# Kernel tuning notes

Hardware: AMD Instinct MI355X
Metric: run time of the kernel (lower is better)

## Reference

```python
import math
import jax, jax.numpy as jnp
from jax import lax


D_MODEL = 1024
BATCH = 4
SEQ = 8192
DEPTH = 2

A_HEADS = 4
A_HEAD_DIM = 64
A_V_DIM = 2 * A_HEAD_DIM
A_WIDTH = A_HEADS * A_V_DIM
A_COLS = 3 * A_WIDTH
R_HEAD = 64
R_WIDTH = D_MODEL - A_WIDTH
R_HEADS = R_WIDTH // R_HEAD
N_DIR = 2
DECAY_LORA = 64
ICL_LORA = 64
GATE_LORA = 128
R_COLS = 3 * R_WIDTH + N_DIR * (DECAY_LORA + ICL_LORA) + GATE_LORA
R_SPLITS = (R_WIDTH, 2 * R_WIDTH, 3 * R_WIDTH,
            3 * R_WIDTH + N_DIR * DECAY_LORA,
            3 * R_WIDTH + N_DIR * (DECAY_LORA + ICL_LORA))
IN_COLS = A_COLS + R_COLS
D_FF = 4 * D_MODEL
ROPE_THETA = 10000.0
Q_BLOCK = 128
NORM_EPS = 1e-6
SUBLN_EPS = 1e-5
GN_EPS = 64e-5
N_MOD = 6


def rmsnorm(x, g, eps=NORM_EPS):
    x32 = x.astype(jnp.float32)
    y = x32 * lax.rsqrt(jnp.mean(x32 * x32, axis=-1, keepdims=True) + eps)
    return (y * g.astype(jnp.float32)).astype(x.dtype)


def rope_tables(seq, dim):
    inv = 1.0 / (ROPE_THETA ** (jnp.arange(0, dim, 2, dtype=jnp.float32) / dim))
    ang = jnp.arange(seq, dtype=jnp.float32)[:, None] * inv[None, :]
    return jnp.cos(ang), jnp.sin(ang)


def apply_rope(t, cos, sin):
    t32 = t.astype(jnp.float32)
    half = t.shape[-1] // 2
    t1, t2 = t32[..., :half], t32[..., half:]
    c = cos[None, :, None, None, :]
    s = sin[None, :, None, None, :]
    return jnp.concatenate([t1 * c - t2 * s, t1 * s + t2 * c], axis=-1).astype(t.dtype)


def diff_attention(zq, zk, zv, lam_q1, lam_k1, lam_q2, lam_k2, subln_w, lam_init):
    f32 = jnp.float32
    B, S, _ = zq.shape
    q = zq.reshape(B, S, A_HEADS, 2, A_HEAD_DIM)
    k = zk.reshape(B, S, A_HEADS, 2, A_HEAD_DIM)
    v = zv.reshape(B, S, A_HEADS, A_V_DIM)
    cos, sin = rope_tables(S, A_HEAD_DIM)
    q = apply_rope(q, cos, sin)
    k = apply_rope(k, cos, sin)
    lam = (jnp.exp(jnp.sum(lam_q1.astype(f32) * lam_k1.astype(f32)))
           - jnp.exp(jnp.sum(lam_q2.astype(f32) * lam_k2.astype(f32))) + lam_init)
    n_blocks = S // Q_BLOCK
    qb = q.reshape(B, n_blocks, Q_BLOCK, A_HEADS, 2, A_HEAD_DIM).swapaxes(0, 1)
    scale = A_HEAD_DIM ** -0.5

    def block(q_blk):
        s = jnp.einsum('bqhcd,bkhcd->bhcqk', q_blk, k).astype(f32) * scale
        p = jax.nn.softmax(s, axis=-1)
        w = p[:, :, 0] - lam * p[:, :, 1]
        return jnp.einsum('bhqk,bkhe->bqhe', w.astype(v.dtype), v)

    o = lax.map(block, qb)
    o = o.swapaxes(0, 1).reshape(B, S, A_HEADS, A_V_DIM).astype(f32)
    o = o * lax.rsqrt(jnp.mean(o * o, axis=-1, keepdims=True) + SUBLN_EPS)
    o = o * subln_w.astype(f32) * (1.0 - lam_init)
    return o.reshape(B, S, A_WIDTH).astype(zq.dtype)


def centred_shift_mix(z, mu):
    zp = jnp.pad(z, ((0, 0), (1, 1), (0, 0)))
    nb = 0.5 * (zp[:, :-2] + zp[:, 2:])
    return z + mu.astype(z.dtype) * (nb - z)


def rwkv7_step(state, inp):
    r_t, w_t, k_t, v_t, kk_t, a_t = inp
    sa = jnp.einsum('dbhvk,dbhk->dbhv', state, kk_t)
    state = (state * w_t[..., None, :]
             - sa[..., :, None] * (kk_t * a_t)[..., None, :]
             + v_t[..., :, None] * k_t[..., None, :])
    y = jnp.einsum('dbhvk,dbhk->dbhv', state, r_t)
    return state, y


def rwkv7_bidirectional(z, mu, w0, w2, a0, a2, g2, k_k, k_a, r_k, lnx_w, lnx_b):
    f32 = jnp.float32
    B, S, _ = z.shape
    z = centred_shift_mix(z, mu)
    r, k, v, zd, za, zg = jnp.split(z.astype(f32), R_SPLITS, axis=-1)
    zd = zd.reshape(B, S, N_DIR, DECAY_LORA)
    za = za.reshape(B, S, N_DIR, ICL_LORA)
    wl = w0.astype(f32) + jnp.einsum('bsdr,drc->bsdc', jnp.tanh(zd), w2.astype(f32))
    wl = -jax.nn.softplus(-wl) - 0.5
    decay = jnp.exp(-jnp.exp(wl))
    a = jax.nn.sigmoid(a0.astype(f32) + jnp.einsum('bsdr,drc->bsdc', za, a2.astype(f32)))
    g = jnp.einsum('bsr,rc->bsc', jax.nn.sigmoid(zg), g2.astype(f32))
    heads = lambda t: t.reshape(t.shape[:-1] + (R_HEADS, R_HEAD))
    kk = heads(k * k_k.astype(f32))
    kk = kk / jnp.maximum(jnp.sqrt(jnp.sum(kk * kk, axis=-1, keepdims=True)), 1e-12)
    kd = k[:, :, None, :] * (1.0 + (a - 1.0) * k_a.astype(f32))
    rh, vh = heads(r), heads(v)
    decay_h, a_h, kd_h = heads(decay), heads(a), heads(kd)

    def dir_shared(t):
        return jnp.stack([t, jnp.flip(t, 1)], 0).transpose(2, 0, 1, 3, 4)

    def dir_own(t):
        return jnp.stack([t[:, :, 0], jnp.flip(t[:, :, 1], 1)], 0).transpose(2, 0, 1, 3, 4)

    xs = (dir_shared(rh), dir_own(decay_h), dir_own(kd_h),
          dir_shared(vh), dir_shared(kk), dir_own(a_h))
    state0 = jnp.zeros((N_DIR, B, R_HEADS, R_HEAD, R_HEAD), f32)
    _, ys = lax.scan(rwkv7_step, state0, xs)
    y = (ys[:, 0] + jnp.flip(ys[:, 1], 0)).transpose(1, 0, 2, 3)
    mean = jnp.mean(y, axis=-1, keepdims=True)
    var = jnp.mean(jnp.square(y - mean), axis=-1, keepdims=True)
    y = ((y - mean) * lax.rsqrt(var + GN_EPS)).reshape(B, S, R_WIDTH)
    y = y * lnx_w.astype(f32) + lnx_b.astype(f32)
    bonus = jnp.sum(rh[:, :, None] * kd_h * r_k.astype(f32), axis=-1, keepdims=True) * vh[:, :, None]
    y = y + jnp.sum(bonus, axis=2).reshape(B, S, R_WIDTH)
    return (y * g).astype(z.dtype)


def setup_inputs(seed: int = 0) -> dict:
    key = jax.random.key(seed)
    ks = iter(jax.random.split(key, 32))
    L, D, f32 = DEPTH, D_MODEL, jnp.float32

    def nrm(shape, scale):
        return jax.random.normal(next(ks), shape, f32) * scale

    x = nrm((BATCH, SEQ, D), 1.0)
    c = nrm((BATCH, D), 1.0)
    w_ada = nrm((L, D, N_MOD * D), 0.5 * D ** -0.5)
    b_ada = nrm((L, N_MOD * D), 0.02)
    norm1 = 1.0 + nrm((L, D), 0.02)
    norm2 = 1.0 + nrm((L, D), 0.02)
    w_in = nrm((L, D, IN_COLS), D ** -0.5)
    w_out = nrm((L, D, D), D ** -0.5)
    lam_q1 = nrm((L, A_HEAD_DIM), 0.1)
    lam_k1 = nrm((L, A_HEAD_DIM), 0.1)
    lam_q2 = nrm((L, A_HEAD_DIM), 0.1)
    lam_k2 = nrm((L, A_HEAD_DIM), 0.1)
    subln_w = 1.0 + nrm((L, A_V_DIM), 0.02)
    tshift_mu = jax.random.uniform(next(ks), (L, R_COLS), f32)
    ramp = (jnp.arange(R_WIDTH, dtype=f32) / (R_WIDTH - 1)) ** 0.9
    decay_w0 = (-6.0 + 5.0 * ramp + 0.5)[None, None, :] + nrm((L, N_DIR, R_WIDTH), 0.3)
    decay_w2 = nrm((L, N_DIR, DECAY_LORA, R_WIDTH), 0.5 * DECAY_LORA ** -0.5)
    icl_a0 = nrm((L, N_DIR, R_WIDTH), 0.3)
    icl_a2 = nrm((L, N_DIR, ICL_LORA, R_WIDTH), ICL_LORA ** -0.5)
    gate_g2 = nrm((L, GATE_LORA, R_WIDTH), GATE_LORA ** -0.5)
    k_k = 0.85 + nrm((L, R_WIDTH), 0.05)
    k_a = 1.0 + nrm((L, R_WIDTH), 0.05)
    r_k = nrm((L, R_HEADS, R_HEAD), 0.1)
    lnx_w = 1.0 + nrm((L, R_WIDTH), 0.02)
    lnx_b = nrm((L, R_WIDTH), 0.02)
    w_up = nrm((L, D, D_FF), D ** -0.5)
    w_down = nrm((L, D_FF, D), D_FF ** -0.5)
    norm_f = 1.0 + nrm((D,), 0.02)
    return {'x': x, 'c': c, 'w_ada': w_ada, 'b_ada': b_ada, 'norm1': norm1, 'norm2': norm2,
            'w_in': w_in, 'w_out': w_out, 'lam_q1': lam_q1, 'lam_k1': lam_k1,
            'lam_q2': lam_q2, 'lam_k2': lam_k2, 'subln_w': subln_w, 'tshift_mu': tshift_mu,
            'decay_w0': decay_w0, 'decay_w2': decay_w2, 'icl_a0': icl_a0, 'icl_a2': icl_a2,
            'gate_g2': gate_g2, 'k_k': k_k, 'k_a': k_a, 'r_k': r_k, 'lnx_w': lnx_w,
            'lnx_b': lnx_b, 'w_up': w_up, 'w_down': w_down, 'norm_f': norm_f}


def reference(x, c, w_ada, b_ada, norm1, norm2, w_in, w_out, lam_q1, lam_k1, lam_q2, lam_k2,
              subln_w, tshift_mu, decay_w0, decay_w2, icl_a0, icl_a2, gate_g2, k_k, k_a, r_k,
              lnx_w, lnx_b, w_up, w_down, norm_f):
    for l in range(DEPTH):
        lam_init = 0.8 - 0.6 * math.exp(-0.3 * l)
        mod = jax.nn.silu(c) @ w_ada[l] + b_ada[l]
        sh1, sc1, gt1, sh2, sc2, gt2 = [m[:, None, :] for m in jnp.split(mod, N_MOD, axis=-1)]
        h = rmsnorm(x, norm1[l]) * (1.0 + sc1) + sh1
        proj = jnp.einsum('bsd,dc->bsc', h, w_in[l])
        zq = proj[..., :A_WIDTH]
        zk = proj[..., A_WIDTH:2 * A_WIDTH]
        zv = proj[..., 2 * A_WIDTH:A_COLS]
        zr = proj[..., A_COLS:]
        att = diff_attention(zq, zk, zv, lam_q1[l], lam_k1[l], lam_q2[l], lam_k2[l],
                             subln_w[l], lam_init)
        rec = rwkv7_bidirectional(zr, tshift_mu[l], decay_w0[l], decay_w2[l], icl_a0[l],
                                  icl_a2[l], gate_g2[l], k_k[l], k_a[l], r_k[l],
                                  lnx_w[l], lnx_b[l])
        mix = jnp.einsum('bsd,de->bse', jnp.concatenate([att, rec], axis=-1), w_out[l])
        x = x + gt1 * mix
        h = rmsnorm(x, norm2[l]) * (1.0 + sc2) + sh2
        u = jnp.square(jax.nn.relu(jnp.einsum('bsd,df->bsf', h, w_up[l])))
        x = x + gt2 * jnp.einsum('bsf,fd->bsd', u, w_down[l])
    return rmsnorm(x, norm_f)
```

## Files before the change

### kernel.hip

```cpp
#include <hip/hip_runtime.h>
#include <hip/hip_bf16.h>
#include <hip/hip_cooperative_groups.h>
#include <cstdio>
#include <cmath>
namespace cg = cooperative_groups;

#define DEVI __device__ __forceinline__
using bf16 = __hip_bfloat16;
typedef short bf16x8 __attribute__((ext_vector_type(8)));
typedef short s16x4 __attribute__((ext_vector_type(4)));
typedef float f32x16 __attribute__((ext_vector_type(16)));
typedef float f32x4 __attribute__((ext_vector_type(4)));
typedef unsigned u32x4 __attribute__((ext_vector_type(4)));
typedef unsigned u32x2 __attribute__((ext_vector_type(2)));

constexpr int NTOK = 32768, SEQ = 8192, DM = 1024, LDP = 3456, DFF = 4096;
constexpr int NTHR = 512;
constexpr size_t MiB = 1024 * 1024;
constexpr size_t OFF_WT_IN = 0;
constexpr size_t OFF_WT_OUT = OFF_WT_IN + (size_t)3456 * 1024 * 2;
constexpr size_t OFF_WT_UP = OFF_WT_OUT + (size_t)1024 * 1024 * 2;
constexpr size_t OFF_WT_DOWN = OFF_WT_UP + (size_t)4096 * 1024 * 2;
constexpr size_t OFF_W2T = OFF_WT_DOWN + (size_t)4096 * 1024 * 2;
constexpr size_t OFF_A2T = OFF_W2T + (size_t)2 * 512 * 64 * 2;
constexpr size_t OFF_G2T = OFF_A2T + (size_t)2 * 512 * 64 * 2;
constexpr size_t OFF_U = 26 * MiB;
constexpr size_t OFF_ZL = OFF_U + 216 * MiB;
constexpr size_t OFF_H = OFF_U + 256 * MiB;
constexpr size_t OFF_OMW = OFF_H + 64 * MiB;
// ... 18 lines not shown
  asm volatile("s_waitcnt vmcnt(0) lgkmcnt(0)" ::: "memory");
  __syncthreads();
  target += gridDim.x;
  if (threadIdx.x == 0) {
    __builtin_amdgcn_fence(__ATOMIC_RELEASE, "agent");
    asm volatile("s_waitcnt vmcnt(0)" ::: "memory");
    __hip_atomic_fetch_add(bar, 1u, __ATOMIC_RELAXED, __HIP_MEMORY_SCOPE_AGENT);
    while (__hip_atomic_load(bar, __ATOMIC_RELAXED, __HIP_MEMORY_SCOPE_AGENT) < target) __builtin_amdgcn_s_sleep(2);
    __builtin_amdgcn_fence(__ATOMIC_ACQUIRE, "agent");
    asm volatile("s_waitcnt vmcnt(0)" ::: "memory");
  }
  __syncthreads();
}
#define GSYNC() grid_barrier(gbar, gtarget)
struct Params;
DEVI char* ws_launder(char* w) { asm volatile("" : "+v"(w)); return w; }
#define WSV(p) ws_launder((p).ws)
DEVI int tid_opaque() { int t = threadIdx.x; asm volatile("" : "+v"(t)); return t; }
DEVI int crow(int r, int hi) { return (r & 3) + 8 * (r >> 2) + 4 * hi; }
DEVI unsigned cvtpk(float lo, float hi) {
  unsigned r; asm volatile("v_cvt_pk_bf16_f32 %0, %1, %2" : "=v"(r) : "v"(lo), "v"(hi)); return r;
}
DEVI unsigned short f2bf(float x) { return (unsigned short)(cvtpk(x, 0.f) & 0xffffu); }
DEVI float bf2f(unsigned short u) { return __uint_as_float(((unsigned)u) << 16); }
DEVI float bflo(unsigned u) { return __uint_as_float(u << 16); }
DEVI float bfhi(unsigned u) { return __uint_as_float(u & 0xffff0000u); }
template <int CTRL> DEVI float dppf(float x) {
  return __builtin_bit_cast(float, __builtin_amdgcn_mov_dpp(__builtin_bit_cast(int, x), CTRL, 0xf, 0xf, true));
}
DEVI float red8(float x) { x += dppf<0xB1>(x); x += dppf<0x4E>(x); x += dppf<0x141>(x); return x; }
DEVI float red16(float x) { x = red8(x); x += dppf<0x128>(x); return x; }
// ... 54 lines not shown
    tile[k * 65 + n + 0] = v[0]; tile[k * 65 + n + 1] = v[1]; tile[k * 65 + n + 2] = v[2]; tile[k * 65 + n + 3] = v[3];
  }
  __syncthreads();
  {
    const int n = tid >> 3, kc = (tid & 7) * 8; float f[8];
#pragma unroll
    for (int j = 0; j < 8; ++j) f[j] = tile[(kc + j) * 65 + n];
    *(u32x4*)&dst[(size_t)(n0 + n) * lddst + k0 + kc] = pack8(f);
  }
  __syncthreads();
}
DEVI void phase_conv(const Params& p, int l, char* lds) {
  float* tile = (float*)lds;
  for (int it = blockIdx.x; it < 3216; it += gridDim.x) {
    const float* src; bf16* dst; int K, N, t = it;
    char* wsb = p.ws; asm volatile("" : "+v"(wsb));
    if (t < 864) { src = p.w_in + (size_t)l * 1024 * 3456; dst = (bf16*)(wsb + OFF_WT_IN); K = 1024; N = 3456; }
    else if ((t -= 864) < 256) { src = p.w_out + (size_t)l * 1024 * 1024; dst = (bf16*)(wsb + OFF_WT_OUT); K = 1024; N = 1024; }
    else if ((t -= 256) < 1024) { src = p.w_up + (size_t)l * 1024 * 4096; dst = (bf16*)(wsb + OFF_WT_UP); K = 1024; N = 4096; }
    else if ((t -= 1024) < 1024) { src = p.w_down + (size_t)l * 4096 * 1024; dst = (bf16*)(wsb + OFF_WT_DOWN); K = 4096; N = 1024; }
    else if ((t -= 1024) < 16) { const int d = t >> 3; t &= 7; src = p.decay_w2 + (size_t)(l * 2 + d) * 64 * 512; dst = (bf16*)(wsb + OFF_W2T) + d * 512 * 64; K = 64; N = 512; }
    else if ((t -= 16) < 16) { const int d = t >> 3; t &= 7; src = p.icl_a2 + (size_t)(l * 2 + d) * 64 * 512; dst = (bf16*)(wsb + OFF_A2T) + d * 512 * 64; K = 64; N = 512; }
    else { t -= 16; src = p.gate_g2 + (size_t)l * 128 * 512; dst = (bf16*)(wsb + OFF_G2T); K = 128; N = 512; }
    const int nt = N / 64; const int kt = t / nt, ntile = t % nt;
    conv_tile(src, N, dst, K, kt * 64, ntile * 64, tile);
  }
}

DEVI void phase_norm(const float* __restrict__ xin, const float* __restrict__ g, const float* __restrict__ modl, int shoff, int scoff,
                     bf16* __restrict__ H) {
  const int tid = tid_opaque(), w = tid >> 6, lane = tid & 63;
// ... 159 lines not shown
  char* V_lds = lds; char* K_lds = lds + 2 * SHM_V;
  float* wsl = (float*)(lds + 2 * SHM_V + 2 * SHM_K) + wid * 64; float* li_l = wsl; float* al_l = wsl + 32;
  const size_t rowQ = (size_t)b * SEQ + (size_t)qb * 128 + wq * 32;
  const bf16* Kh = PJ + (size_t)b * SEQ * LDP + 512 + h * 128;
  float m1 = -1e30f, l1 = 0; f32x16 o1[4] = {}; bf16x8 qr[4];
  { const bf16* Qw = PJ + (rowQ + r32) * LDP + h * 128 + cmp * 64 + hi * 8;
#pragma unroll
    for (int d0 = 0; d0 < 4; ++d0) qr[d0] = *(const bf16x8*)(Qw + d0 * 16); }
  const int sr = tid >> 4, sc = (tid & 15) * 8, vst0 = v_st(sr, sc), vst1 = v_st(32 + sr, sc);
  const int vb0 = (int)(uintptr_t)V_lds + v_rd_base(lane);
  int kof0[4], kof1[4];
#pragma unroll
  for (int d0 = 0; d0 < 4; ++d0) { const int cb = ((cmp * 4 + d0) * 16 + hi * 8) * 2; kof0[d0] = KSWZ(r32, cb); kof1[d0] = KSWZ(32 + r32, cb); }
  bf16x8 vs0, vs1, ks0, ks1;
  const bf16* kpA = Kh + (size_t)sr * LDP + sc; const bf16* kpB = kpA + (size_t)32 * LDP;
  asm volatile("" : "+v"(kpA), "+v"(kpB));
#define SLOAD() do { vs0 = *(const bf16x8*)(kpA + 512); vs1 = *(const bf16x8*)(kpB + 512); ks0 = *(const bf16x8*)(kpA); ks1 = *(const bf16x8*)(kpB); \
    kpA += (size_t)64 * LDP; kpB += (size_t)64 * LDP; } while (0)
#define SWRITE(bb) do { *(bf16x8*)(V_lds + (bb) * SHM_V + vst0) = vs0; *(bf16x8*)(V_lds + (bb) * SHM_V + vst1) = vs1; const int kc = sc * 2; \
    *(bf16x8*)(K_lds + (bb) * SHM_K + KSWZ(sr, kc)) = ks0; *(bf16x8*)(K_lds + (bb) * SHM_K + KSWZ(32 + sr, kc)) = ks1; } while (0)
#define RESC(a, o) do { if (__any((a) < 1.f)) { if (hi == 0) al_l[r32] = (a); asm volatile("s_waitcnt lgkmcnt(0)" ::: "memory"); \
    _Pragma("unroll") for (int d = 0; d < 4; ++d) _Pragma("unroll") for (int r = 0; r < 16; ++r) o[d][r] *= al_l[crow(r, hi)]; } } while (0)
  constexpr int NT = SEQ / 64;
  SLOAD(); SWRITE(0); __syncthreads();
  for (int j = 0; j < NT; ++j) {
    if (j + 1 < NT) SLOAD();
    const char* Kb = K_lds + (j & 1) * SHM_K; const int vb = vb0 + (j & 1) * SHM_V;
    f32x16 p0 = {}, p1 = {}; float mn, al; bf16x8 pa0, pa1, pa2, pa3;
#pragma unroll
    for (int d0 = 0; d0 < 4; ++d0) {
      const bf16x8 b0 = *reinterpret_cast<const bf16x8*>(Kb + kof0[d0]);
// ... 25 lines not shown
      for (int r = 0; r < 16; ++r) X[(d * 16 + r) * 64] = o1[d][r];
  }
  __syncthreads();
  if (cmp == 0 && do_store) {
    float sw[4];
#pragma unroll
    for (int d = 0; d < 4; ++d) sw[d] = subw[d * 32 + r32] * one_m_li;
    bf16* Ow = PJ + (rowQ + 4 * hi) * LDP + h * 128 + r32;
#pragma unroll
    for (int r = 0; r < 16; ++r) {
      float s = 0;
#pragma unroll
      for (int d = 0; d < 4; ++d) { const float v = o1[d][r] - X[(d * 16 + r) * 64]; o1[d][r] = v; s += v * v; }
      s = red16(s); s += __shfl_xor(s, 16);
      const float rs = rsqrtf(s * (1.f / 128.f) + 1e-5f);
      bf16* orp = Ow + (size_t)((r & 3) + 8 * (r >> 2)) * LDP; asm volatile("" : "+v"(orp));
#pragma unroll
      for (int d = 0; d < 4; ++d) *(unsigned short*)&orp[d * 32] = f2bf(o1[d][r] * rs * sw[d]);
    }
  }
  __syncthreads();
}

DEVI void shiftmix8(const bf16* __restrict__ PJ, size_t R, int pos, int col, const float* __restrict__ mu, float* z) {
  float zc[8], zp[8], zn[8];
  unpack8(*(const u32x4*)&PJ[R * LDP + col], zc);
  if (pos > 0) unpack8(*(const u32x4*)&PJ[(R - 1) * LDP + col], zp); else { for (int j = 0; j < 8; ++j) zp[j] = 0.f; }
  if (pos < SEQ - 1) unpack8(*(const u32x4*)&PJ[(R + 1) * LDP + col], zn); else { for (int j = 0; j < 8; ++j) zn[j] = 0.f; }
#pragma unroll
  for (int j = 0; j < 8; ++j) z[j] = zc[j] + mu[j] * (0.5f * (zp[j] + zn[j]) - zc[j]);
}
DEVI void phase_zl(const Params& p, int l) {
  const bf16* PJ = (const bf16*)(WSV(p) + OFF_U); bf16* ZL = (bf16*)(WSV(p) + OFF_ZL);
  const float* mu = p.tshift_mu + (size_t)l * 1920 + 1536;
  for (int idx = blockIdx.x * NTHR + tid_opaque(); idx < NTOK * 48; idx += gridDim.x * NTHR) {
    const int R = idx / 48, ch = idx % 48, j0 = ch * 8, pos = R & (SEQ - 1);
    float m8[8], z[8];
#pragma unroll
    for (int j = 0; j < 8; ++j) m8[j] = mu[j0 + j];
    shiftmix8(PJ, R, pos, 3072 + j0, m8, z);
    if (j0 < 128) { for (int j = 0; j < 8; ++j) z[j] = tanhf(z[j]); }
    else if (j0 >= 256) { for (int j = 0; j < 8; ++j) z[j] = sigmoidf_(z[j]); }
    *(u32x4*)&ZL[(size_t)R * 384 + j0] = pack8(z);
  }
}

constexpr int SC_T = 16;
constexpr int SC_DIR = 5 * SC_T * 64 + SC_T * 8;
constexpr int SC_BUF = 2 * SC_DIR;
constexpr int SC_SY = 2 * SC_BUF;
struct ScRaw { u32x2 c0, c1, c2, p0, p1, p2, n0, n1, n2, au, om; };
#define SC_BAR() asm volatile("s_waitcnt lgkmcnt(0)\n\ts_barrier" ::: "memory")
DEVI void phase_scan(const Params& p, int l, char* lds) {
  const bf16* PJ = (const bf16*)(WSV(p) + OFF_U);
  const bf16* Aa = (const bf16*)(WSV(p) + OFF_A);
  const _Float16* OM = (const _Float16*)(WSV(p) + OFF_OMW);
  _Float16* YH = (_Float16*)(WSV(p) + OFF_H);
  float* L = (float*)lds;
  const int tid = tid_opaque(), wid = tid >> 6, lane = tid & 63, l16 = lane & 15;
  const bool producer = wid >= 4;
  const int stid = tid & 255;
  const int wdir = (wid >> 1) & 1, rowl = (wid & 1) * 4 + (lane >> 4);
  const int si = stid >> 4, sn = (stid & 15) * 4;
  constexpr int NCH = SEQ / SC_T;
  for (int it = blockIdx.x; it < 256; it += gridDim.x) {
    const int q8 = it & 7, h = (it >> 3) & 7, b = it >> 6;
    const int cbase = h * 64 + sn;
    float mur[4], muk[4], muv[4], kk4[4], ka4[4];
#pragma unroll
    for (int j = 0; j < 4; ++j) {
      mur[j] = p.tshift_mu[l * 1920 + cbase + j]; muk[j] = p.tshift_mu[l * 1920 + 512 + cbase + j]; muv[j] = p.tshift_mu[l * 1920 + 1024 + cbase + j];
      kk4[j] = p.k_k[l * 512 + cbase + j]; ka4[j] = p.k_a[l * 512 + cbase + j];
    }
    float S0 = 0.f, S1 = 0.f, S2 = 0.f, S3 = 0.f;
    ScRaw xa0, xb0, xa1, xb1;
#define SC_LOAD(chk_, d_, RW) do { const int s = (chk_) * SC_T + si; const int pos = (d_) ? (SEQ - 1 - s) : s; const size_t R = (size_t)b * SEQ + pos; \
      const bf16* base = PJ + R * LDP + 1536 + cbase; const u32x2 z2 = {0u, 0u}; \
      RW.c0 = *(const u32x2*)(base); RW.c1 = *(const u32x2*)(base + 512); RW.c2 = *(const u32x2*)(base + 1024); \
      RW.p0 = z2; RW.p1 = z2; RW.p2 = z2; RW.n0 = z2; RW.n1 = z2; RW.n2 = z2; \
      if (pos > 0) { RW.p0 = *(const u32x2*)(base - LDP); RW.p1 = *(const u32x2*)(base - LDP + 512); RW.p2 = *(const u32x2*)(base - LDP + 1024); } \
      if (pos < SEQ - 1) { RW.n0 = *(const u32x2*)(base + LDP); RW.n1 = *(const u32x2*)(base + LDP + 512); RW.n2 = *(const u32x2*)(base + LDP + 1024); } \
      RW.au = *(const u32x2*)&Aa[(R * 2 + (d_)) * 512 + cbase]; RW.om = *(const u32x2*)&OM[(R * 2 + (d_)) * 512 + cbase]; } while (0)
#define SC_MIX(dst, c, pp, nn, mu) do { float zc_[4] = {bflo(c[0]), bfhi(c[0]), bflo(c[1]), bfhi(c[1])}; float zp_[4] = {bflo(pp[0]), bfhi(pp[0]), bflo(pp[1]), bfhi(pp[1])}; \
    float zn_[4] = {bflo(nn[0]), bfhi(nn[0]), bflo(nn[1]), bfhi(nn[1])}; _Pragma("unroll") for (int j = 0; j < 4; ++j) dst[j] = zc_[j] + mu[j] * (0.5f * (zp_[j] + zn_[j]) - zc_[j]); } while (0)
#define SC_PROC(buf_, d_, RW) do { float* sd = L + (buf_) * SC_BUF + (d_) * SC_DIR; float rc[4], kc[4], vc[4]; \
      SC_MIX(rc, RW.c0, RW.p0, RW.n0, mur); SC_MIX(kc, RW.c1, RW.p1, RW.n1, muk); SC_MIX(vc, RW.c2, RW.p2, RW.n2, muv); \
      const float a4[4] = {bflo(RW.au[0]), bfhi(RW.au[0]), bflo(RW.au[1]), bfhi(RW.au[1])}; \
      typedef _Float16 h4 __attribute__((ext_vector_type(4))); const h4 om = __builtin_bit_cast(h4, RW.om); \
      float kq[4], ssq = 0.f; \
      _Pragma("unroll") for (int j = 0; j < 4; ++j) { kq[j] = kc[j] * kk4[j]; ssq += kq[j] * kq[j]; } \
      ssq = red16(ssq); \
      const float inv = 1.f / fmaxf(sqrtf(ssq), 1e-12f); \
      f32x4 w4, k4, b4, kd4, r4; \
      _Pragma("unroll") for (int j = 0; j < 4; ++j) { const float kap = kq[j] * inv; \
        w4[j] = 1.f - (float)om[j]; k4[j] = kap; b4[j] = kap * a4[j]; kd4[j] = kc[j] * (1.f + (a4[j] - 1.f) * ka4[j]); r4[j] = rc[j]; } \
      const int o = si * 64 + sn; \
      *(f32x4*)&sd[o] = w4; *(f32x4*)&sd[SC_T * 64 + o] = k4; *(f32x4*)&sd[2 * SC_T * 64 + o] = b4; \
      *(f32x4*)&sd[3 * SC_T * 64 + o] = kd4; *(f32x4*)&sd[4 * SC_T * 64 + o] = r4; \
      if ((sn >> 3) == q8) { f32x4 v4 = {vc[0], vc[1], vc[2], vc[3]}; *(f32x4*)&sd[5 * SC_T * 64 + si * 8 + (sn & 7)] = v4; } } while (0)
#define SC_WRITEOUT(chk_) do { const int e = stid >> 7, u = stid & 127, i = u >> 3, rl = u & 7; const float* sy = L + SC_SY + ((chk_) & 1) * (2 * SC_T * 8) + e * (SC_T * 8); \
      const int s = (chk_) * SC_T + i; const int pos = e ? (SEQ - 1 - s) : s; \
      YH[((size_t)e * NTOK + (size_t)b * SEQ + pos) * 512 + h * 64 + q8 * 8 + rl] = (_Float16)(sy[i * 8 + rl] * 0.0625f); } while (0)
    if (producer) {
      SC_LOAD(0, 0, xa0); SC_LOAD(0, 1, xb0); SC_PROC(0, 0, xa0); SC_PROC(0, 1, xb0);
      SC_LOAD(1, 0, xa0); SC_LOAD(1, 1, xb0); SC_LOAD(2, 0, xa1); SC_LOAD(2, 1, xb1);
      SC_BAR();
#pragma unroll 1
      for (int chk = 0; chk < NCH; chk += 2) {
        if (chk + 1 < NCH) { SC_PROC(1, 0, xa0); SC_PROC(1, 1, xb0); }
        if (chk + 3 < NCH) { SC_LOAD(chk + 3, 0, xa0); SC_LOAD(chk + 3, 1, xb0); }
        if (chk > 0) SC_WRITEOUT(chk - 1);
        SC_BAR();
        if (chk + 2 < NCH) { SC_PROC(0, 0, xa1); SC_PROC(0, 1, xb1); }
        if (chk + 4 < NCH) { SC_LOAD(chk + 4, 0, xa1); SC_LOAD(chk + 4, 1, xb1); }
        SC_WRITEOUT(chk);
        SC_BAR();
      }
      SC_WRITEOUT(NCH - 1);
    } else {
      SC_BAR();
      __builtin_amdgcn_s_setprio(3);
#pragma unroll 1
      for (int chk = 0; chk < NCH; ++chk) {
        const float* cw = L + (chk & 1) * SC_BUF + wdir * SC_DIR;
        float* sy = L + SC_SY + (chk & 1) * (2 * SC_T * 8) + wdir * (SC_T * 8);
        const float* cl = cw + l16 * 4; const float* cv = cw + 5 * SC_T * 64 + rowl;
        f32x4 w4 = *(const f32x4*)&cl[0], k4 = *(const f32x4*)&cl[SC_T * 64], b4 = *(const f32x4*)&cl[2 * SC_T * 64],
              kd4 = *(const f32x4*)&cl[3 * SC_T * 64], r4 = *(const f32x4*)&cl[4 * SC_T * 64];
        float vv = cv[0], ykeep = 0.f;
#pragma unroll 4
        for (int i = 0; i < SC_T; ++i) {
          f32x4 w4n = w4, k4n = k4, b4n = b4, kd4n = kd4, r4n = r4; float vvn = vv;
          if (i + 1 < SC_T) {
            const int o = (i + 1) * 64;
            w4n = *(const f32x4*)&cl[o]; k4n = *(const f32x4*)&cl[SC_T * 64 + o]; b4n = *(const f32x4*)&cl[2 * SC_T * 64 + o];
            kd4n = *(const f32x4*)&cl[3 * SC_T * 64 + o]; r4n = *(const f32x4*)&cl[4 * SC_T * 64 + o]; vvn = cv[(i + 1) * 8];
          }
          float sa = S0 * k4[0] + S1 * k4[1] + S2 * k4[2] + S3 * k4[3];
          sa = red16(sa);
          S0 = S0 * w4[0] + (vv * kd4[0] - sa * b4[0]);
          S1 = S1 * w4[1] + (vv * kd4[1] - sa * b4[1]);
          S2 = S2 * w4[2] + (vv * kd4[2] - sa * b4[2]);
          S3 = S3 * w4[3] + (vv * kd4[3] - sa * b4[3]);
          float y = S0 * r4[0] + S1 * r4[1] + S2 * r4[2] + S3 * r4[3];
          y = red16(y);
          ykeep = (l16 == i) ? y : ykeep;
          w4 = w4n; k4 = k4n; b4 = b4n; kd4 = kd4n; r4 = r4n; vv = vvn;
          __builtin_amdgcn_sched_barrier(0);
        }
        sy[l16 * 8 + rowl] = ykeep;
        SC_BAR();
      }
      __builtin_amdgcn_s_setprio(0);
    }
    __syncthreads();
#undef SC_LOAD
#undef SC_PROC
#undef SC_MIX
#undef SC_WRITEOUT
  }
}

DEVI void phase_post(const Params& p, int l) {
  bf16* PJ = (bf16*)(WSV(p) + OFF_U);
  const bf16* Aa = (const bf16*)(WSV(p) + OFF_A);
  const bf16* G = (const bf16*)(WSV(p) + OFF_G);
  const _Float16* YH = (const _Float16*)(WSV(p) + OFF_H);
  const int tid = tid_opaque(), wid = tid >> 6, lane = tid & 63, c0 = lane * 8;
  float mur[8], muk[8], muv[8], ka[8], rk[8], lw[8], lb[8];
#pragma unroll
  for (int j = 0; j < 8; ++j) {
    mur[j] = p.tshift_mu[l * 1920 + c0 + j]; muk[j] = p.tshift_mu[l * 1920 + 512 + c0 + j]; muv[j] = p.tshift_mu[l * 1920 + 1024 + c0 + j];
    ka[j] = p.k_a[l * 512 + c0 + j]; rk[j] = p.r_k[l * 512 + c0 + j]; lw[j] = p.lnx_w[l * 512 + c0 + j]; lb[j] = p.lnx_b[l * 512 + c0 + j];
  }
  for (int R = blockIdx.x * 8 + wid; R < NTOK; R += gridDim.x * 8) {
    const int pos = R & (SEQ - 1);
    float y[8];
    { typedef _Float16 h8 __attribute__((ext_vector_type(8)));
      const h8 yf = *(const h8*)&YH[(size_t)R * 512 + c0], yb = *(const h8*)&YH[((size_t)NTOK + R) * 512 + c0];
#pragma unroll
      for (int j = 0; j < 8; ++j) y[j] = ((float)yf[j] + (float)yb[j]) * 16.f; }
    float s1 = 0;
#pragma unroll
    for (int j = 0; j < 8; ++j) s1 += y[j];
    const float mean = red8(s1) * (1.f / 64.f);
    float s2 = 0;
#pragma unroll
    for (int j = 0; j < 8; ++j) { y[j] -= mean; s2 += y[j] * y[j]; }
    const float rstd = rsqrtf(red8(s2) * (1.f / 64.f) + 64e-5f);
    float rr[8], kk[8], vv[8], a0[8], a1[8], g8[8];
    shiftmix8(PJ, R, pos, 1536 + c0, mur, rr);
    shiftmix8(PJ, R, pos, 2048 + c0, muk, kk);
    shiftmix8(PJ, R, pos, 2560 + c0, muv, vv);
    unpack8(*(const u32x4*)&Aa[((size_t)R * 2 + 0) * 512 + c0], a0);
    unpack8(*(const u32x4*)&Aa[((size_t)R * 2 + 1) * 512 + c0], a1);
    unpack8(*(const u32x4*)&G[(size_t)R * 512 + c0], g8);
#ifdef NAIVE_G
    { const bf16* ZLp = (const bf16*)(WSV(p) + OFF_ZL) + (size_t)R * 384 + 256; const float* g2 = p.gate_g2 + (size_t)l * 128 * 512 + c0;
      for (int j = 0; j < 8; ++j) g8[j] = 0.f;
      for (int k = 0; k < 128; ++k) { const float sv = bf2f(*(const unsigned short*)&ZLp[k]);
        for (int j = 0; j < 8; ++j) g8[j] += sv * g2[(size_t)k * 512 + j]; } }
#endif
#ifdef NAIVE_G2T
    { const bf16* ZLp = (const bf16*)(WSV(p) + OFF_ZL) + (size_t)R * 384 + 256; const bf16* g2t = (const bf16*)(WSV(p) + OFF_G2T) + (size_t)c0 * 128;
      for (int j = 0; j < 8; ++j) g8[j] = 0.f;
      for (int k = 0; k < 128; ++k) { const float sv = bf2f(*(const unsigned short*)&ZLp[k]);
        for (int j = 0; j < 8; ++j) g8[j] += sv * bf2f(*(const unsigned short*)&g2t[(size_t)j * 128 + k]); } }
#endif
// ... 54 lines not shown
#define cosT ((const float*)(WSV(p) + OFF_COS))
#define sinT ((const float*)(WSV(p) + OFF_SIN))
__global__ void __launch_bounds__(NTHR) fwd_megakernel(Params p) {
  extern __shared__ __attribute__((aligned(16))) char lds[];
  cg::grid_group grid = cg::this_grid();
  const int nb = gridDim.x, bid = blockIdx.x;
  unsigned* gbar = (unsigned*)(p.ws + OFF_BAR); unsigned gtarget = 0;
  grid.sync();
  phase_mod(p, lds);
  phase_rope(p);
  phase_conv(p, 0, lds);
  GSYNC();

  for (int l = 0; l < 2; ++l) {
    const float* xin = (l == 0) ? p.x : p.out;
    const float* modl = MODP + (size_t)l * 4 * 6144; asm volatile("" : "+v"(modl));
    if (l > 0) phase_conv(p, l, lds);
    phase_norm(xin, p.norm1 + l * DM, modl, 0, 1024, H);
    GSYNC();
#ifdef REP_G1
    for (int rep = 0; rep < 2; ++rep)
#endif
    for (int it = bid; it < 128 * 14; it += nb) {
      const int mt = it / 14, nt = it % 14;
      gemm_tile(H, DM, WT_IN, DM, DM, mt * 256, nt * 256, lds,
        [&](f32x16& c0, f32x16& c1, f32x16& c2, f32x16& c3, int m, int nw, int hi) {
          if (nw >= LDP) return;
          bf16* dst = PJ + (size_t)m * LDP + nw + 4 * hi;
          if (nw < 1024) {
            const int pos = m & (SEQ - 1);
            const float* ct = cosT + pos * 32 + 4 * hi; const float* st = sinT + pos * 32 + 4 * hi;
// ... 58 lines not shown
      else if (g < 4) { Ap = ZL + 128 + d * 64; Bp = A2T + d * 512 * 64; ldb = 64; KK = 64; }
      else { Ap = ZL + 256; Bp = G2T; ldb = 128; KK = 128; }
      const float* w0 = p.decay_w0 + (size_t)(l * 2 + d) * 512; const float* a0 = p.icl_a0 + (size_t)(l * 2 + d) * 512;
      gemm_tile(Ap, 384, Bp, ldb, KK, mt * 256, nt * 256, lds,
        [&](f32x16& c0, f32x16& c1, f32x16& c2, f32x16& c3, int m, int nw, int hi) {
          auto tile_ = [&](const f32x16& c, const int j) {
#pragma unroll
            for (int gq = 0; gq < 4; ++gq) {
              const int col = nw + 32 * j + 8 * gq + 4 * hi;
              float o[4];
              if (g < 2) {
                const f32x4 w0c = *(const f32x4*)&w0[col];
#pragma unroll
                for (int e = 0; e < 4; ++e) {
                  const float nx = -(c[4 * gq + e] + w0c[e]);
                  const float sp = fmaxf(nx, 0.f) + log1pf(expf(-fabsf(nx)));
                  const float ee = expf(-sp - 0.5f);
                  o[e] = -expm1f(-ee);
                }
                typedef _Float16 h4 __attribute__((ext_vector_type(4)));
                h4 hv = {(_Float16)o[0], (_Float16)o[1], (_Float16)o[2], (_Float16)o[3]};
                *(h4*)&OMW[((size_t)m * 2 + d) * 512 + col] = hv;
              } else if (g < 4) {
                const f32x4 a0c = *(const f32x4*)&a0[col];
#pragma unroll
                for (int e = 0; e < 4; ++e) o[e] = 1.f / (1.f + expf(-(c[4 * gq + e] + a0c[e])));
                *(u32x2*)&AA[((size_t)m * 2 + d) * 512 + col] = pk4(o[0], o[1], o[2], o[3]);
              } else {
                *(u32x2*)&GG[(size_t)m * 512 + col] = pk4(c[4 * gq], c[4 * gq + 1], c[4 * gq + 2], c[4 * gq + 3]);
              }
            }
                    };
          tile_(c0, 0); tile_(c1, 1); tile_(c2, 2); tile_(c3, 3);

        });
    }
    GSYNC();
#ifndef SKIP_SCAN
    phase_scan(p, l, lds);
#ifdef REP_SCAN
    phase_scan(p, l, lds);
#endif
#endif
    GSYNC();
#ifndef SKIP_POST
    phase_post(p, l);
#endif
    GSYNC();
    for (int it = bid; it < 128 * 4; it += nb) {
      const int mt = it >> 2, nt = it & 3;
      gemm_tile(PJ, LDP, WT_OUT, DM, DM, mt * 256, nt * 256, lds,
        [&](f32x16& c0, f32x16& c1, f32x16& c2, f32x16& c3, int m, int nw, int hi) {
          const int b = m >> 13; const float* gt = modl + b * 6144 + 2048 + nw + 4 * hi;
          const float* xi = xin + (size_t)m * DM + nw + 4 * hi; float* xo = p.out + (size_t)m * DM + nw + 4 * hi;
          auto tile_ = [&](const f32x16& c, const int j) {
#pragma unroll
            for (int g = 0; g < 4; ++g) {
// ... 80 lines not shown
```

Baseline: 8.590 ms.

## Precompute token-shift mix in separate phase, streamline scan inner loop and fast math

Adds a grid-wide phase that computes the bidirectional token-shift mix once and writes mixed r/k back into the projection buffer and v into a separate buffer. The scan and post phases then load only current rows instead of neighbours, which cuts redundant loads and math. The scan recurrence is rewritten with packed two-wide float ops and a per-step partial output store reduced later. Fast exp/log intrinsics replace precise ones in decay/ICL epilogues, and pointers are laundered as global address space. The cost is an extra grid barrier and an extra pass over memory for the mix phase, plus some loss of precision from the fast intrinsics.

```diff
diff --git a/kernel.hip b/kernel.hip
--- a/kernel.hip
+++ b/kernel.hip
@@ -13,6 +13,7 @@
 typedef float f32x4 __attribute__((ext_vector_type(4)));
 typedef unsigned u32x4 __attribute__((ext_vector_type(4)));
 typedef unsigned u32x2 __attribute__((ext_vector_type(2)));
+typedef float f32x2 __attribute__((ext_vector_type(2)));
 
 constexpr int NTOK = 32768, SEQ = 8192, DM = 1024, LDP = 3456, DFF = 4096;
 constexpr int NTHR = 512;
@@ -61,7 +62,9 @@
 }
 #define GSYNC() grid_barrier(gbar, gtarget)
 struct Params;
-DEVI char* ws_launder(char* w) { asm volatile("" : "+v"(w)); return w; }
+#define GAS __attribute__((address_space(1)))
+template <class T> DEVI T* launder(T* q) { unsigned long long u = (unsigned long long)q; asm volatile("" : "+v"(u)); return (T*)(GAS T*)u; }
+DEVI char* ws_launder(char* w) { return launder(w); }
 #define WSV(p) ws_launder((p).ws)
 DEVI int tid_opaque() { int t = threadIdx.x; asm volatile("" : "+v"(t)); return t; }
 DEVI int crow(int r, int hi) { return (r & 3) + 8 * (r >> 2) + 4 * hi; }
@@ -146,7 +149,7 @@
   float* tile = (float*)lds;
   for (int it = blockIdx.x; it < 3216; it += gridDim.x) {
     const float* src; bf16* dst; int K, N, t = it;
-    char* wsb = p.ws; asm volatile("" : "+v"(wsb));
+    char* wsb = launder(p.ws);
     if (t < 864) { src = p.w_in + (size_t)l * 1024 * 3456; dst = (bf16*)(wsb + OFF_WT_IN); K = 1024; N = 3456; }
     else if ((t -= 864) < 256) { src = p.w_out + (size_t)l * 1024 * 1024; dst = (bf16*)(wsb + OFF_WT_OUT); K = 1024; N = 1024; }
     else if ((t -= 256) < 1024) { src = p.w_up + (size_t)l * 1024 * 4096; dst = (bf16*)(wsb + OFF_WT_UP); K = 1024; N = 4096; }
@@ -336,7 +339,7 @@
   for (int d0 = 0; d0 < 4; ++d0) { const int cb = ((cmp * 4 + d0) * 16 + hi * 8) * 2; kof0[d0] = KSWZ(r32, cb); kof1[d0] = KSWZ(32 + r32, cb); }
   bf16x8 vs0, vs1, ks0, ks1;
   const bf16* kpA = Kh + (size_t)sr * LDP + sc; const bf16* kpB = kpA + (size_t)32 * LDP;
-  asm volatile("" : "+v"(kpA), "+v"(kpB));
+  kpA = launder(kpA); kpB = launder(kpB);
 #define SLOAD() do { vs0 = *(const bf16x8*)(kpA + 512); vs1 = *(const bf16x8*)(kpB + 512); ks0 = *(const bf16x8*)(kpA); ks1 = *(const bf16x8*)(kpB); \
     kpA += (size_t)64 * LDP; kpB += (size_t)64 * LDP; } while (0)
 #define SWRITE(bb) do { *(bf16x8*)(V_lds + (bb) * SHM_V + vst0) = vs0; *(bf16x8*)(V_lds + (bb) * SHM_V + vst1) = vs1; const int kc = sc * 2; \
@@ -392,7 +395,7 @@
       for (int d = 0; d < 4; ++d) { const float v = o1[d][r] - X[(d * 16 + r) * 64]; o1[d][r] = v; s += v * v; }
       s = red16(s); s += __shfl_xor(s, 16);
       const float rs = rsqrtf(s * (1.f / 128.f) + 1e-5f);
-      bf16* orp = Ow + (size_t)((r & 3) + 8 * (r >> 2)) * LDP; asm volatile("" : "+v"(orp));
+      bf16* orp = launder(Ow + (size_t)((r & 3) + 8 * (r >> 2)) * LDP);
 #pragma unroll
       for (int d = 0; d < 4; ++d) *(unsigned short*)&orp[d * 32] = f2bf(o1[d][r] * rs * sw[d]);
     }
@@ -423,17 +426,33 @@
   }
 }
 
+DEVI void phase_mix(const Params& p, int l) {
+  bf16* PJm = (bf16*)(WSV(p) + OFF_U); bf16* VV = (bf16*)(WSV(p) + OFF_ZL);
+  const float* mu = p.tshift_mu + (size_t)l * 1920;
+  for (int idx = blockIdx.x * NTHR + tid_opaque(); idx < NTOK * 192; idx += gridDim.x * NTHR) {
+    const int R = idx / 192, col = (idx % 192) * 8, pos = R & (SEQ - 1);
+    float m8[8], z[8];
+#pragma unroll
+    for (int j = 0; j < 8; ++j) m8[j] = mu[col + j];
+    shiftmix8(PJm, R, pos, 1536 + col, m8, z);
+    if (col < 1024) *(u32x4*)&PJm[(size_t)R * LDP + 512 + col] = pack8(z);
+    else *(u32x4*)&VV[(size_t)R * 512 + (col - 1024)] = pack8(z);
+  }
+}
+
 constexpr int SC_T = 16;
 constexpr int SC_DIR = 5 * SC_T * 64 + SC_T * 8;
 constexpr int SC_BUF = 2 * SC_DIR;
 constexpr int SC_SY = 2 * SC_BUF;
-struct ScRaw { u32x2 c0, c1, c2, p0, p1, p2, n0, n1, n2, au, om; };
+struct ScRaw { u32x2 c0, c1, c2, au, om; };
 #define SC_BAR() asm volatile("s_waitcnt lgkmcnt(0)\n\ts_barrier" ::: "memory")
+template <int MODE>
 DEVI void phase_scan(const Params& p, int l, char* lds) {
   const bf16* PJ = (const bf16*)(WSV(p) + OFF_U);
   const bf16* Aa = (const bf16*)(WSV(p) + OFF_A);
   const _Float16* OM = (const _Float16*)(WSV(p) + OFF_OMW);
   _Float16* YH = (_Float16*)(WSV(p) + OFF_H);
+  const bf16* VV = (const bf16*)(WSV(p) + OFF_ZL);
   float* L = (float*)lds;
   const int tid = tid_opaque(), wid = tid >> 6, lane = tid & 63, l16 = lane & 15;
   const bool producer = wid >= 4;
@@ -444,54 +463,55 @@
   for (int it = blockIdx.x; it < 256; it += gridDim.x) {
     const int q8 = it & 7, h = (it >> 3) & 7, b = it >> 6;
     const int cbase = h * 64 + sn;
-    float mur[4], muk[4], muv[4], kk4[4], ka4[4];
-#pragma unroll
-    for (int j = 0; j < 4; ++j) {
-      mur[j] = p.tshift_mu[l * 1920 + cbase + j]; muk[j] = p.tshift_mu[l * 1920 + 512 + cbase + j]; muv[j] = p.tshift_mu[l * 1920 + 1024 + cbase + j];
-      kk4[j] = p.k_k[l * 512 + cbase + j]; ka4[j] = p.k_a[l * 512 + cbase + j];
-    }
-    float S0 = 0.f, S1 = 0.f, S2 = 0.f, S3 = 0.f;
+    float kk4[4], ka4[4];
+#pragma unroll
+    for (int j = 0; j < 4; ++j) { kk4[j] = p.k_k[l * 512 + cbase + j]; ka4[j] = p.k_a[l * 512 + cbase + j]; }
+    f32x2 Sa = {0.f, 0.f}, Sb = {0.f, 0.f};
     ScRaw xa0, xb0, xa1, xb1;
 #define SC_LOAD(chk_, d_, RW) do { const int s = (chk_) * SC_T + si; const int pos = (d_) ? (SEQ - 1 - s) : s; const size_t R = (size_t)b * SEQ + pos; \
-      const bf16* base = PJ + R * LDP + 1536 + cbase; const u32x2 z2 = {0u, 0u}; \
-      RW.c0 = *(const u32x2*)(base); RW.c1 = *(const u32x2*)(base + 512); RW.c2 = *(const u32x2*)(base + 1024); \
-      RW.p0 = z2; RW.p1 = z2; RW.p2 = z2; RW.n0 = z2; RW.n1 = z2; RW.n2 = z2; \
-      if (pos > 0) { RW.p0 = *(const u32x2*)(base - LDP); RW.p1 = *(const u32x2*)(base - LDP + 512); RW.p2 = *(const u32x2*)(base - LDP + 1024); } \
-      if (pos < SEQ - 1) { RW.n0 = *(const u32x2*)(base + LDP); RW.n1 = *(const u32x2*)(base + LDP + 512); RW.n2 = *(const u32x2*)(base + LDP + 1024); } \
+      const bf16* base = PJ + R * LDP + 512 + cbase; \
+      RW.c0 = *(const u32x2*)(base); RW.c1 = *(const u32x2*)(base + 512); RW.c2 = *(const u32x2*)(VV + R * 512 + cbase); \
       RW.au = *(const u32x2*)&Aa[(R * 2 + (d_)) * 512 + cbase]; RW.om = *(const u32x2*)&OM[(R * 2 + (d_)) * 512 + cbase]; } while (0)
-#define SC_MIX(dst, c, pp, nn, mu) do { float zc_[4] = {bflo(c[0]), bfhi(c[0]), bflo(c[1]), bfhi(c[1])}; float zp_[4] = {bflo(pp[0]), bfhi(pp[0]), bflo(pp[1]), bfhi(pp[1])}; \
-    float zn_[4] = {bflo(nn[0]), bfhi(nn[0]), bflo(nn[1]), bfhi(nn[1])}; _Pragma("unroll") for (int j = 0; j < 4; ++j) dst[j] = zc_[j] + mu[j] * (0.5f * (zp_[j] + zn_[j]) - zc_[j]); } while (0)
-#define SC_PROC(buf_, d_, RW) do { float* sd = L + (buf_) * SC_BUF + (d_) * SC_DIR; float rc[4], kc[4], vc[4]; \
-      SC_MIX(rc, RW.c0, RW.p0, RW.n0, mur); SC_MIX(kc, RW.c1, RW.p1, RW.n1, muk); SC_MIX(vc, RW.c2, RW.p2, RW.n2, muv); \
+#define SC_PROC(buf_, d_, RW) do { float* sd = L + (buf_) * SC_BUF + (d_) * SC_DIR; \
+      const float rc[4] = {bflo(RW.c0[0]), bfhi(RW.c0[0]), bflo(RW.c0[1]), bfhi(RW.c0[1])}; \
+      const float kc[4] = {bflo(RW.c1[0]), bfhi(RW.c1[0]), bflo(RW.c1[1]), bfhi(RW.c1[1])}; \
       const float a4[4] = {bflo(RW.au[0]), bfhi(RW.au[0]), bflo(RW.au[1]), bfhi(RW.au[1])}; \
       typedef _Float16 h4 __attribute__((ext_vector_type(4))); const h4 om = __builtin_bit_cast(h4, RW.om); \
       float kq[4], ssq = 0.f; \
       _Pragma("unroll") for (int j = 0; j < 4; ++j) { kq[j] = kc[j] * kk4[j]; ssq += kq[j] * kq[j]; } \
       ssq = red16(ssq); \
-      const float inv = 1.f / fmaxf(sqrtf(ssq), 1e-12f); \
+      const float inv = rsqrtf(fmaxf(ssq, 1e-24f)); \
       f32x4 w4, k4, b4, kd4, r4; \
       _Pragma("unroll") for (int j = 0; j < 4; ++j) { const float kap = kq[j] * inv; \
         w4[j] = 1.f - (float)om[j]; k4[j] = kap; b4[j] = kap * a4[j]; kd4[j] = kc[j] * (1.f + (a4[j] - 1.f) * ka4[j]); r4[j] = rc[j]; } \
       const int o = si * 64 + sn; \
       *(f32x4*)&sd[o] = w4; *(f32x4*)&sd[SC_T * 64 + o] = k4; *(f32x4*)&sd[2 * SC_T * 64 + o] = b4; \
       *(f32x4*)&sd[3 * SC_T * 64 + o] = kd4; *(f32x4*)&sd[4 * SC_T * 64 + o] = r4; \
-      if ((sn >> 3) == q8) { f32x4 v4 = {vc[0], vc[1], vc[2], vc[3]}; *(f32x4*)&sd[5 * SC_T * 64 + si * 8 + (sn & 7)] = v4; } } while (0)
-#define SC_WRITEOUT(chk_) do { const int e = stid >> 7, u = stid & 127, i = u >> 3, rl = u & 7; const float* sy = L + SC_SY + ((chk_) & 1) * (2 * SC_T * 8) + e * (SC_T * 8); \
+      if ((sn >> 3) == q8) { f32x4 v4 = {bflo(RW.c2[0]), bfhi(RW.c2[0]), bflo(RW.c2[1]), bfhi(RW.c2[1])}; *(f32x4*)&sd[5 * SC_T * 64 + si * 8 + (sn & 7)] = v4; } } while (0)
+#define SC_WRITEOUT2(chk_, sb_) do { const int e = stid >> 7, u = stid & 127, i = u >> 3, rl = u & 7; \
+      const float* sy = L + SC_SY + (sb_) * (2 * SC_T * 128) + e * (SC_T * 128) + (i * 8 + rl) * 16; \
+      const f32x4 q0 = *(const f32x4*)&sy[0], q1 = *(const f32x4*)&sy[4], q2 = *(const f32x4*)&sy[8], q3 = *(const f32x4*)&sy[12]; \
+      const float tot = ((q0[0] + q0[1]) + (q0[2] + q0[3])) + ((q1[0] + q1[1]) + (q1[2] + q1[3])) + ((q2[0] + q2[1]) + (q2[2] + q2[3])) + ((q3[0] + q3[1]) + (q3[2] + q3[3])); \
       const int s = (chk_) * SC_T + i; const int pos = e ? (SEQ - 1 - s) : s; \
-      YH[((size_t)e * NTOK + (size_t)b * SEQ + pos) * 512 + h * 64 + q8 * 8 + rl] = (_Float16)(sy[i * 8 + rl] * 0.0625f); } while (0)
+      YH[((size_t)e * NTOK + (size_t)b * SEQ + pos) * 512 + h * 64 + q8 * 8 + rl] = (_Float16)(tot * 0.0625f); } while (0)
+#define SC_WRITEOUT(chk_) SC_WRITEOUT2(chk_, (chk_) & 1)
     if (producer) {
       SC_LOAD(0, 0, xa0); SC_LOAD(0, 1, xb0); SC_PROC(0, 0, xa0); SC_PROC(0, 1, xb0);
       SC_LOAD(1, 0, xa0); SC_LOAD(1, 1, xb0); SC_LOAD(2, 0, xa1); SC_LOAD(2, 1, xb1);
       SC_BAR();
 #pragma unroll 1
       for (int chk = 0; chk < NCH; chk += 2) {
-        if (chk + 1 < NCH) { SC_PROC(1, 0, xa0); SC_PROC(1, 1, xb0); }
-        if (chk + 3 < NCH) { SC_LOAD(chk + 3, 0, xa0); SC_LOAD(chk + 3, 1, xb0); }
-        if (chk > 0) SC_WRITEOUT(chk - 1);
+        if (MODE != 2) {
+        SC_PROC(1, 0, xa0); SC_PROC(1, 1, xb0);
+        { const int cw_ = chk > 0 ? chk - 1 : 0; SC_WRITEOUT2(cw_, (chk + 1) & 1); }
+        { const int cl_ = chk + 3 < NCH ? chk + 3 : NCH - 1; SC_LOAD(cl_, 0, xa0); SC_LOAD(cl_, 1, xb0); }
+        }
         SC_BAR();
-        if (chk + 2 < NCH) { SC_PROC(0, 0, xa1); SC_PROC(0, 1, xb1); }
-        if (chk + 4 < NCH) { SC_LOAD(chk + 4, 0, xa1); SC_LOAD(chk + 4, 1, xb1); }
-        SC_WRITEOUT(chk);
+        if (MODE != 2) {
+        SC_PROC(0, 0, xa1); SC_PROC(0, 1, xb1);
+        SC_WRITEOUT2(chk, 0);
+        { const int cl_ = chk + 4 < NCH ? chk + 4 : NCH - 1; SC_LOAD(cl_, 0, xa1); SC_LOAD(cl_, 1, xb1); }
+        }
         SC_BAR();
       }
       SC_WRITEOUT(NCH - 1);
@@ -501,32 +521,33 @@
 #pragma unroll 1
       for (int chk = 0; chk < NCH; ++chk) {
         const float* cw = L + (chk & 1) * SC_BUF + wdir * SC_DIR;
-        float* sy = L + SC_SY + (chk & 1) * (2 * SC_T * 8) + wdir * (SC_T * 8);
+        float* sy = L + SC_SY + (chk & 1) * (2 * SC_T * 128) + wdir * (SC_T * 128) + rowl * 16 + l16;
         const float* cl = cw + l16 * 4; const float* cv = cw + 5 * SC_T * 64 + rowl;
         f32x4 w4 = *(const f32x4*)&cl[0], k4 = *(const f32x4*)&cl[SC_T * 64], b4 = *(const f32x4*)&cl[2 * SC_T * 64],
               kd4 = *(const f32x4*)&cl[3 * SC_T * 64], r4 = *(const f32x4*)&cl[4 * SC_T * 64];
-        float vv = cv[0], ykeep = 0.f;
+        float vv = cv[0], ylast = 0.f;
 #pragma unroll 4
-        for (int i = 0; i < SC_T; ++i) {
+        for (int i = 0; i < (MODE == 1 ? 0 : SC_T); ++i) {
+          if (i > 0) sy[(i - 1) * 128] = ylast;
           f32x4 w4n = w4, k4n = k4, b4n = b4, kd4n = kd4, r4n = r4; float vvn = vv;
           if (i + 1 < SC_T) {
             const int o = (i + 1) * 64;
             w4n = *(const f32x4*)&cl[o]; k4n = *(const f32x4*)&cl[SC_T * 64 + o]; b4n = *(const f32x4*)&cl[2 * SC_T * 64 + o];
             kd4n = *(const f32x4*)&cl[3 * SC_T * 64 + o]; r4n = *(const f32x4*)&cl[4 * SC_T * 64 + o]; vvn = cv[(i + 1) * 8];
           }
-          float sa = S0 * k4[0] + S1 * k4[1] + S2 * k4[2] + S3 * k4[3];
-          sa = red16(sa);
-          S0 = S0 * w4[0] + (vv * kd4[0] - sa * b4[0]);
-          S1 = S1 * w4[1] + (vv * kd4[1] - sa * b4[1]);
-          S2 = S2 * w4[2] + (vv * kd4[2] - sa * b4[2]);
-          S3 = S3 * w4[3] + (vv * kd4[3] - sa * b4[3]);
-          float y = S0 * r4[0] + S1 * r4[1] + S2 * r4[2] + S3 * r4[3];
-          y = red16(y);
-          ykeep = (l16 == i) ? y : ykeep;
+          __builtin_amdgcn_sched_barrier(0);
+          const f32x2 ka = {k4[0], k4[1]}, kb = {k4[2], k4[3]}, wa = {w4[0], w4[1]}, wb = {w4[2], w4[3]}, ba = {b4[0], b4[1]}, bb = {b4[2], b4[3]};
+          const f32x2 kda = {kd4[0], kd4[1]}, kdb = {kd4[2], kd4[3]}, ra = {r4[0], r4[1]}, rb = {r4[2], r4[3]};
+          f32x2 t = Sa * ka; t = Sb * kb + t;
+          const float sa = red16(t[0] + t[1]);
+          const f32x2 ua = kda * vv - ba * sa, ub = kdb * vv - bb * sa;
+          Sa = Sa * wa + ua; Sb = Sb * wb + ub;
+          f32x2 yy = Sa * ra; yy = Sb * rb + yy;
+          ylast = yy[0] + yy[1];
           w4 = w4n; k4 = k4n; b4 = b4n; kd4 = kd4n; r4 = r4n; vv = vvn;
           __builtin_amdgcn_sched_barrier(0);
         }
-        sy[l16 * 8 + rowl] = ykeep;
+        sy[(SC_T - 1) * 128] = ylast;
         SC_BAR();
       }
       __builtin_amdgcn_s_setprio(0);
@@ -534,8 +555,8 @@
     __syncthreads();
 #undef SC_LOAD
 #undef SC_PROC
-#undef SC_MIX
 #undef SC_WRITEOUT
+#undef SC_WRITEOUT2
   }
 }
 
@@ -545,10 +566,10 @@
   const bf16* G = (const bf16*)(WSV(p) + OFF_G);
   const _Float16* YH = (const _Float16*)(WSV(p) + OFF_H);
   const int tid = tid_opaque(), wid = tid >> 6, lane = tid & 63, c0 = lane * 8;
-  float mur[8], muk[8], muv[8], ka[8], rk[8], lw[8], lb[8];
+  const bf16* VV = (const bf16*)(WSV(p) + OFF_ZL);
+  float ka[8], rk[8], lw[8], lb[8];
 #pragma unroll
   for (int j = 0; j < 8; ++j) {
-    mur[j] = p.tshift_mu[l * 1920 + c0 + j]; muk[j] = p.tshift_mu[l * 1920 + 512 + c0 + j]; muv[j] = p.tshift_mu[l * 1920 + 1024 + c0 + j];
     ka[j] = p.k_a[l * 512 + c0 + j]; rk[j] = p.r_k[l * 512 + c0 + j]; lw[j] = p.lnx_w[l * 512 + c0 + j]; lb[j] = p.lnx_b[l * 512 + c0 + j];
   }
   for (int R = blockIdx.x * 8 + wid; R < NTOK; R += gridDim.x * 8) {
@@ -567,9 +588,9 @@
     for (int j = 0; j < 8; ++j) { y[j] -= mean; s2 += y[j] * y[j]; }
     const float rstd = rsqrtf(red8(s2) * (1.f / 64.f) + 64e-5f);
     float rr[8], kk[8], vv[8], a0[8], a1[8], g8[8];
-    shiftmix8(PJ, R, pos, 1536 + c0, mur, rr);
-    shiftmix8(PJ, R, pos, 2048 + c0, muk, kk);
-    shiftmix8(PJ, R, pos, 2560 + c0, muv, vv);
+    unpack8(*(const u32x4*)&PJ[(size_t)R * LDP + 512 + c0], rr);
+    unpack8(*(const u32x4*)&PJ[(size_t)R * LDP + 1024 + c0], kk);
+    unpack8(*(const u32x4*)&VV[(size_t)R * 512 + c0], vv);
     unpack8(*(const u32x4*)&Aa[((size_t)R * 2 + 0) * 512 + c0], a0);
     unpack8(*(const u32x4*)&Aa[((size_t)R * 2 + 1) * 512 + c0], a1);
     unpack8(*(const u32x4*)&G[(size_t)R * 512 + c0], g8);
@@ -654,7 +675,7 @@
 
   for (int l = 0; l < 2; ++l) {
     const float* xin = (l == 0) ? p.x : p.out;
-    const float* modl = MODP + (size_t)l * 4 * 6144; asm volatile("" : "+v"(modl));
+    const float* modl = launder(MODP + (size_t)l * 4 * 6144);
     if (l > 0) phase_conv(p, l, lds);
     phase_norm(xin, p.norm1 + l * DM, modl, 0, 1024, H);
     GSYNC();
@@ -743,9 +764,9 @@
 #pragma unroll
                 for (int e = 0; e < 4; ++e) {
                   const float nx = -(c[4 * gq + e] + w0c[e]);
-                  const float sp = fmaxf(nx, 0.f) + log1pf(expf(-fabsf(nx)));
-                  const float ee = expf(-sp - 0.5f);
-                  o[e] = -expm1f(-ee);
+                  const float sp = fmaxf(nx, 0.f) + __logf(1.f + __expf(-fabsf(nx)));
+                  const float ee = __expf(-sp - 0.5f);
+                  o[e] = ee < 0.03125f ? ee * (1.f - ee * (0.5f - ee * (1.f / 6.f - ee * (1.f / 24.f)))) : 1.f - __expf(-ee);
                 }
                 typedef _Float16 h4 __attribute__((ext_vector_type(4)));
                 h4 hv = {(_Float16)o[0], (_Float16)o[1], (_Float16)o[2], (_Float16)o[3]};
@@ -753,7 +774,7 @@
               } else if (g < 4) {
                 const f32x4 a0c = *(const f32x4*)&a0[col];
 #pragma unroll
-                for (int e = 0; e < 4; ++e) o[e] = 1.f / (1.f + expf(-(c[4 * gq + e] + a0c[e])));
+                for (int e = 0; e < 4; ++e) o[e] = 1.f / (1.f + __expf(-(c[4 * gq + e] + a0c[e])));
                 *(u32x2*)&AA[((size_t)m * 2 + d) * 512 + col] = pk4(o[0], o[1], o[2], o[3]);
               } else {
                 *(u32x2*)&GG[(size_t)m * 512 + col] = pk4(c[4 * gq], c[4 * gq + 1], c[4 * gq + 2], c[4 * gq + 3]);
@@ -765,11 +786,13 @@
         });
     }
     GSYNC();
+    phase_mix(p, l);
+    GSYNC();
 #ifndef SKIP_SCAN
-    phase_scan(p, l, lds);
 #ifdef REP_SCAN
-    phase_scan(p, l, lds);
-#endif
+    phase_scan<REP_SCAN>(p, l, lds);
+#endif
+    phase_scan<0>(p, l, lds);
 #endif
     GSYNC();
 #ifndef SKIP_POST
```

After: 8.044 ms. 6.4% less time.
